# Kernel optimization log

Measured on AMD Instinct MI355X. Metric: run time of the kernel, lower is better.

Reference implementation:

```python
"""Interleaved hybrid decoder trunk: 4 pre-norm residual layers alternating
differential softmax attention (layers 0, 2) and HGRN2 gated linear recurrence
with state expansion (layers 1, 3). Every layer is followed by a dense SwiGLU FFN.
One final RMSNorm.

Inputs:
  x          (BATCH, SEQ, D_MODEL) float32 residual stream
  positions  (BATCH, SEQ) int32 absolute token positions (rotary)
  parameters stacked per layer / per mixer-layer (see setup_inputs)
Output:
  (BATCH, SEQ, D_MODEL)
"""
import math
import jax, jax.numpy as jnp
from jax import lax

D_MODEL = 1024
BATCH = 16
SEQ = 4096
DEPTH = 4

N_MIXERS = 2
N_ATTN_LAYERS = (DEPTH + 1) // 2
N_HGRN_LAYERS = DEPTH // 2

ATTN_HEADS = 8
ATTN_HEAD_DIM = 64
ATTN_V_DIM = 2 * ATTN_HEAD_DIM
ROPE_THETA = 10000.0
Q_BLOCK = 128
SUBLN_EPS = 1e-5
LAMBDA_STD = 0.1

HG_HEADS = 8
HG_KEY_DIM = D_MODEL // HG_HEADS
HG_VAL_DIM = D_MODEL // HG_HEADS
CHUNK = 16
GNORM_EPS = 1e-6

FFN_HIDDEN = ((8 * D_MODEL // 3 + 255) // 256) * 256
NORM_EPS = 1e-6
MAX_POS_OFFSET = 1024


F32 = jnp.float32


def rms_norm(x, w, eps=NORM_EPS):
    xf = x.astype(F32)
    y = xf * lax.rsqrt(jnp.mean(xf * xf, axis=-1, keepdims=True) + eps)
    return (y * w.astype(F32)).astype(x.dtype)


def rope_tables(positions):
    inv_freq = 1.0 / (ROPE_THETA ** (jnp.arange(0, ATTN_HEAD_DIM, 2, dtype=F32) / ATTN_HEAD_DIM))
    ang = positions.astype(F32)[..., None] * inv_freq
    return jnp.cos(ang), jnp.sin(ang)


def apply_rope(t, cos, sin):
    tf = t.astype(F32)
    t1, t2 = jnp.split(tf, 2, axis=-1)
    c = cos[:, :, None, None, :]
    s = sin[:, :, None, None, :]
    return jnp.concatenate([t1 * c - t2 * s, t2 * c + t1 * s], axis=-1).astype(t.dtype)


def lambda_init_fn(layer_idx):
    return 0.8 - 0.6 * math.exp(-0.3 * layer_idx)


def diff_attention(h, cos, sin, w_in, w_out, lq1, lk1, lq2, lk2, subln_w, lambda_init):
    B, S, _ = h.shape
    qkv = h @ w_in
    q, k, v = jnp.split(qkv, [D_MODEL, 2 * D_MODEL], axis=-1)
    q = apply_rope(q.reshape(B, S, ATTN_HEADS, 2, ATTN_HEAD_DIM), cos, sin)
    k = apply_rope(k.reshape(B, S, ATTN_HEADS, 2, ATTN_HEAD_DIM), cos, sin)
    v = v.reshape(B, S, ATTN_HEADS, ATTN_V_DIM)
    lam = (jnp.exp(jnp.sum(lq1.astype(F32) * lk1.astype(F32)))
           - jnp.exp(jnp.sum(lq2.astype(F32) * lk2.astype(F32))) + lambda_init)
    scale = ATTN_HEAD_DIM ** -0.5
    n_blk = S // Q_BLOCK
    q_blocks = q.reshape(B, n_blk, Q_BLOCK, ATTN_HEADS, 2, ATTN_HEAD_DIM).transpose(1, 0, 2, 3, 4, 5)
    k_idx = jnp.arange(S)

    def block(args):
        qb, blk = args
        s = jnp.einsum('bqhcd,bkhcd->bhcqk', qb, k).astype(F32) * scale
        q_idx = blk * Q_BLOCK + jnp.arange(Q_BLOCK)
        causal = k_idx[None, :] <= q_idx[:, None]
        s = jnp.where(causal, s, jnp.finfo(F32).min)
        p = jax.nn.softmax(s, axis=-1)
        a = p[:, :, 0] - lam * p[:, :, 1]
        return jnp.einsum('bhqk,bkhe->bqhe', a.astype(v.dtype), v)

    o = lax.map(block, (q_blocks, jnp.arange(n_blk)))
    o = o.transpose(1, 0, 2, 3, 4).reshape(B, S, ATTN_HEADS, ATTN_V_DIM)
    o = rms_norm(o, subln_w, SUBLN_EPS).astype(F32) * (1.0 - lambda_init)
    return o.reshape(B, S, D_MODEL).astype(h.dtype) @ w_out


def hgrn2_mixer(h, w_in, w_out, gnorm_w, lb):
    B, S, _ = h.shape
    n_c = S // CHUNK
    q, fz, i, g = jnp.split(h @ w_in, 4, axis=-1)
    f = lb.astype(F32) + (1.0 - lb.astype(F32)) * jax.nn.sigmoid(fz.astype(F32))
    k = 1.0 - f
    logf = jnp.log(f)

    def to_chunks(t):
        return t.reshape(B, n_c, CHUNK, HG_HEADS, -1).transpose(0, 3, 1, 2, 4)

    qc = to_chunks(jax.nn.silu(q.astype(F32)))
    kc = to_chunks(k)
    vc = to_chunks(i.astype(F32))
    bc = jnp.cumsum(to_chunks(logf), axis=3)

    qd = qc * jnp.exp(bc)
    kd = kc * jnp.exp(-bc)
    causal = jnp.tril(jnp.ones((CHUNK, CHUNK), dtype=bool))
    A = jnp.where(causal, jnp.einsum('bhncK,bhnjK->bhncj', qd, kd), 0.0)
    o_intra = jnp.einsum('bhncj,bhnjv->bhncv', A, vc)

    b_last = bc[:, :, :, -1:, :]
    k_to_end = kc * jnp.exp(b_last - bc)
    chunk_decay = jnp.exp(b_last[:, :, :, 0, :])

    def step(state, xs):
        qd_n, kend_n, v_n, dec_n = xs
        o_n = jnp.einsum('bhcK,bhKv->bhcv', qd_n, state)
        state = dec_n[..., None] * state + jnp.einsum('bhcK,bhcv->bhKv', kend_n, v_n)
        return state, o_n

    xs = (jnp.moveaxis(qd, 2, 0), jnp.moveaxis(k_to_end, 2, 0),
          jnp.moveaxis(vc, 2, 0), jnp.moveaxis(chunk_decay, 2, 0))
    state0 = jnp.zeros((B, HG_HEADS, HG_KEY_DIM, HG_VAL_DIM), F32)
    _, o_inter = lax.scan(step, state0, xs)
    o = o_intra + jnp.moveaxis(o_inter, 0, 2)
    o = o.transpose(0, 2, 3, 1, 4).reshape(B, S, HG_HEADS, HG_VAL_DIM)
    o = rms_norm(o, gnorm_w, GNORM_EPS) * jax.nn.silu(g.astype(F32)).reshape(B, S, HG_HEADS, HG_VAL_DIM)
    return o.reshape(B, S, D_MODEL).astype(h.dtype) @ w_out


def swiglu(h, w_in, w_out):
    gate, up = jnp.split(h @ w_in, 2, axis=-1)
    return (jax.nn.silu(gate) * up) @ w_out


def setup_inputs(seed: int = 0) -> dict:
    key = jax.random.key(seed)
    ks = jax.random.split(key, 20)
    D = D_MODEL
    nrm = lambda k, shape, s: jax.random.normal(k, shape, F32) * s
    x = jax.random.normal(ks[0], (BATCH, SEQ, D), F32)
    start = jax.random.randint(ks[1], (BATCH, 1), 0, MAX_POS_OFFSET, dtype=jnp.int32)
    positions = (start + jnp.arange(SEQ, dtype=jnp.int32)[None, :]).astype(jnp.int32)
    return {
        "x": x,
        "positions": positions,
        "norm_mix_w": 1.0 + nrm(ks[2], (DEPTH, D), 0.02),
        "norm_ffn_w": 1.0 + nrm(ks[3], (DEPTH, D), 0.02),
        "final_norm_w": 1.0 + nrm(ks[4], (D,), 0.02),
        "attn_w_in": nrm(ks[5], (N_ATTN_LAYERS, D, 3 * D), D ** -0.5),
        "attn_w_out": nrm(ks[6], (N_ATTN_LAYERS, D, D), D ** -0.5),
        "attn_lambda_q1": nrm(ks[7], (N_ATTN_LAYERS, ATTN_HEAD_DIM), LAMBDA_STD),
        "attn_lambda_k1": nrm(ks[8], (N_ATTN_LAYERS, ATTN_HEAD_DIM), LAMBDA_STD),
        "attn_lambda_q2": nrm(ks[9], (N_ATTN_LAYERS, ATTN_HEAD_DIM), LAMBDA_STD),
        "attn_lambda_k2": nrm(ks[10], (N_ATTN_LAYERS, ATTN_HEAD_DIM), LAMBDA_STD),
        "attn_subln_w": 1.0 + nrm(ks[11], (N_ATTN_LAYERS, ATTN_V_DIM), 0.02),
        "hgrn_w_in": nrm(ks[12], (N_HGRN_LAYERS, D, 4 * D), D ** -0.5),
        "hgrn_w_out": nrm(ks[13], (N_HGRN_LAYERS, D, D), D ** -0.5),
        "hgrn_gnorm_w": 1.0 + nrm(ks[14], (N_HGRN_LAYERS, HG_VAL_DIM), 0.02),
        "hgrn_lb_param": nrm(ks[15], (DEPTH, D), 0.1),
        "ffn_w_in": nrm(ks[16], (DEPTH, D, 2 * FFN_HIDDEN), D ** -0.5),
        "ffn_w_out": nrm(ks[17], (DEPTH, FFN_HIDDEN, D), FFN_HIDDEN ** -0.5),
    }


def reference(x, positions, norm_mix_w, norm_ffn_w, final_norm_w,
              attn_w_in, attn_w_out, attn_lambda_q1, attn_lambda_k1, attn_lambda_q2, attn_lambda_k2,
              attn_subln_w, hgrn_w_in, hgrn_w_out, hgrn_gnorm_w, hgrn_lb_param,
              ffn_w_in, ffn_w_out):
    cos, sin = rope_tables(positions)
    lbs = jnp.cumsum(jax.nn.softmax(hgrn_lb_param.astype(F32), axis=0), axis=0)
    lbs = lbs - lbs[0:1]
    for i in range(DEPTH):
        h = rms_norm(x, norm_mix_w[i])
        j = i // N_MIXERS
        if i % N_MIXERS == 0:
            y = diff_attention(h, cos, sin, attn_w_in[j], attn_w_out[j],
                               attn_lambda_q1[j], attn_lambda_k1[j], attn_lambda_q2[j], attn_lambda_k2[j],
                               attn_subln_w[j], lambda_init_fn(i))
        else:
            y = hgrn2_mixer(h, hgrn_w_in[j], hgrn_w_out[j], hgrn_gnorm_w[j], lbs[i])
        x = x + y.astype(x.dtype)
        x = x + swiglu(rms_norm(x, norm_ffn_w[i]), ffn_w_in[i], ffn_w_out[i]).astype(x.dtype)
    return rms_norm(x, final_norm_w)
```

## Files before the change

kernel.hip:

```cpp
#include <hip/hip_runtime.h>
#include <hip/hip_bf16.h>
#include <hip/hip_cooperative_groups.h>
#include <cstdio>
#include <cstdint>
namespace cg = cooperative_groups;
#ifndef MK_ATTN128
#define MK_ATTN128 1
#endif
#ifndef MK_FUSE_COMBINE
#define MK_FUSE_COMBINE 1
#endif
#ifndef MK_ATTN_X2
#define MK_ATTN_X2 1
#endif
#ifndef MK_MULTI
#define MK_MULTI 0
#endif
__device__ __forceinline__ int mk_tid() { int t = threadIdx.x; asm volatile("" : "+v"(t)); return t; }
namespace pg8 {
#define PG8_LAS __attribute__((address_space(3)))
typedef unsigned short bf16_t;
typedef short bf16x8 __attribute__((ext_vector_type(8)));
typedef float f32x4 __attribute__((ext_vector_type(4)));
typedef unsigned u32x4 __attribute__((ext_vector_type(4)));
// ... 43 lines not shown
        const int col0 = (colt & 1023) + wc * 32 + 8 * fq, i0 = (wc & 1) * 16 + 4 * fq;
        const float qs = (t == 0) ? QK_C2 : 1.0f;
        float rs8[8]; PG8_LOAD_RS(rs8, ss);
#pragma unroll
        for (int ai = 0; ai < 2; ++ai) {
            f32x4 c01a[4], c23a[4];
            if (t < 2) {
#pragma unroll
                for (int m = 0; m < 4; ++m) { const float* cp = cs + (size_t)(u.pm * BM + ai * HALF + wr * 64 + m * 16 + fr) * 64 + i0 * 2; c01a[m] = *(const f32x4*)cp; c23a[m] = *(const f32x4*)(cp + 4); }
            }
#pragma unroll
            for (int m = 0; m < 4; ++m) {
                const int row = u.pm * BM + ai * HALF + wr * 64 + m * 16 + fr;
                const float rs = rs8[ai * 4 + m];
                f32x4 c01 = {1.f, 0.f, 1.f, 0.f}, c23 = {1.f, 0.f, 1.f, 0.f};
                if (t < 2) { c01 = c01a[m]; c23 = c23a[m]; }
                bf16_t* rowp = base + (size_t)row * 1024 + col0;
#pragma unroll
                for (int bj = 0; bj < 2; ++bj) {
                    f32x4 v0 = acc[ai][bj][m][0] * rs, v1 = acc[ai][bj][m][1] * rs;
                    if (t < 2) {
                        f32x4 w0, w1;
                        w0[0] = v0[0] * c01[0] - v0[1] * c01[1]; w0[1] = v0[1] * c01[0] + v0[0] * c01[1];
                        w0[2] = v0[2] * c01[2] - v0[3] * c01[3]; w0[3] = v0[3] * c01[2] + v0[2] * c01[3];
                        w1[0] = v1[0] * c23[0] - v1[1] * c23[1]; w1[1] = v1[1] * c23[0] + v1[0] * c23[1];
                        w1[2] = v1[2] * c23[2] - v1[3] * c23[3]; w1[3] = v1[3] * c23[2] + v1[2] * c23[3];
                        v0 = w0 * qs; v1 = w1 * qs;
                    }
                    u32x4 w; w.x = cvt_pk_bf16(v0[0], v0[1]); w.y = cvt_pk_bf16(v0[2], v0[3]); w.z = cvt_pk_bf16(v1[0], v1[1]); w.w = cvt_pk_bf16(v1[2], v1[3]);
                    *(u32x4*)(rowp + bj * HALF) = w;
                }
            }
            asm volatile("" ::: "memory");
        }
    }
};
struct EpiHG {
    static constexpr bool PERM = true, AFTER_DRAIN = false;
    bf16_t* P; const PG8_LAS unsigned char* ss; const float* lb;
    __device__ __forceinline__ void operator()(const f32x4 (&acc)[2][2][4][2], const Unit& u, int wr, int wc, int fr, int fq) const {
        const int colt = u.pn * BM, t = colt >> 10;
        bf16_t* base = P + (size_t)t * TSTRIDE;
        const int col0 = (colt & 1023) + wc * 32 + 8 * fq;
        f32x4 lb0[2] = {{0.f, 0.f, 0.f, 0.f}, {0.f, 0.f, 0.f, 0.f}}, lb1[2] = {{0.f, 0.f, 0.f, 0.f}, {0.f, 0.f, 0.f, 0.f}};
        if (t == 1) {
#pragma unroll
            for (int bj = 0; bj < 2; ++bj) { lb0[bj] = *(const f32x4*)(lb + col0 + bj * HALF); lb1[bj] = *(const f32x4*)(lb + col0 + bj * HALF + 4); }
        }
        float rs8[8]; PG8_LOAD_RS(rs8, ss);
#pragma unroll
        for (int ai = 0; ai < 2; ++ai)
#pragma unroll
            for (int m = 0; m < 4; ++m) {
                const int row = u.pm * BM + ai * HALF + wr * 64 + m * 16 + fr;
                const float rs = rs8[ai * 4 + m];
                bf16_t* rowp = base + (size_t)row * 1024 + col0;
#pragma unroll
                for (int bj = 0; bj < 2; ++bj) {
                    f32x4 v0 = acc[ai][bj][m][0] * rs, v1 = acc[ai][bj][m][1] * rs;
                    u32x4 w;
                    if (t == 1) {
#pragma unroll
                        for (int j = 0; j < 4; ++j) {
                            v0[j] = __logf(lb0[bj][j] + (1.0f - lb0[bj][j]) * sigm(v0[j]));
                            v1[j] = __logf(lb1[bj][j] + (1.0f - lb1[bj][j]) * sigm(v1[j]));
                        }
                        w.x = pk_h2(v0[0], v0[1]); w.y = pk_h2(v0[2], v0[3]); w.z = pk_h2(v1[0], v1[1]); w.w = pk_h2(v1[2], v1[3]);
                    } else {
                        if (t != 2) {
#pragma unroll
                            for (int j = 0; j < 4; ++j) { v0[j] = silu(v0[j]); v1[j] = silu(v1[j]); }
                        }
                        w.x = cvt_pk_bf16(v0[0], v0[1]); w.y = cvt_pk_bf16(v0[2], v0[3]); w.z = cvt_pk_bf16(v1[0], v1[1]); w.w = cvt_pk_bf16(v1[2], v1[3]);
                    }
                    *(u32x4*)(rowp + bj * HALF) = w;
                }
            }
    }
};
struct EpiFFN {
    static constexpr bool PERM = true, AFTER_DRAIN = false;
    bf16_t* H; const PG8_LAS unsigned char* ss;
    __device__ __forceinline__ void operator()(const f32x4 (&acc)[2][2][4][2], const Unit& u, int wr, int wc, int fr, int fq) const {
        const int hcol0 = (u.pn * BM + wc * 32 + 8 * fq) >> 1;
        float rs8[8]; PG8_LOAD_RS(rs8, ss);
#pragma unroll
        for (int ai = 0; ai < 2; ++ai)
#pragma unroll
            for (int m = 0; m < 4; ++m) {
                const int row = u.pm * BM + ai * HALF + wr * 64 + m * 16 + fr;
                const float rs = rs8[ai * 4 + m];
                bf16_t* rowp = H + (size_t)row * 2816 + hcol0;
#pragma unroll
                for (int bj = 0; bj < 2; ++bj) {
                    const f32x4 v0 = acc[ai][bj][m][0] * rs, v1 = acc[ai][bj][m][1] * rs;
                    u32x2 w; w.x = cvt_pk_bf16(silu(v0[0]) * v0[1], silu(v0[2]) * v0[3]); w.y = cvt_pk_bf16(silu(v1[0]) * v1[1], silu(v1[2]) * v1[3]);
                    *(u32x2*)(rowp + bj * 64) = w;
                }
            }
    }
};
__device__ __forceinline__ float bfl(unsigned w) { return __builtin_bit_cast(float, w << 16); }
__device__ __forceinline__ float bfh(unsigned w) { return __builtin_bit_cast(float, w & 0xffff0000u); }
struct EpiRes {
    static constexpr bool PERM = true, AFTER_DRAIN = false;
    bf16_t* xn; float* ssn;
    __device__ __forceinline__ void operator()(const f32x4 (&acc)[2][2][4][2], const Unit& u, int wr, int wc, int fr, int fq) const {
        const int col0 = u.pn * BM + wc * 32 + 8 * fq;
#pragma unroll
        for (int ai = 0; ai < 2; ++ai) {
            u32x4 bres[4][2];
#pragma unroll
            for (int m = 0; m < 4; ++m)
#pragma unroll
                for (int bj = 0; bj < 2; ++bj) bres[m][bj] = *(const u32x4*)(xn + (size_t)(u.pm * BM + ai * HALF + wr * 64 + m * 16 + fr) * 1024 + col0 + bj * HALF);
#pragma unroll
            for (int m = 0; m < 4; ++m) {
                const int row = u.pm * BM + ai * HALF + wr * 64 + m * 16 + fr;
                bf16_t* rowp = xn + (size_t)row * 1024 + col0;
                float s = 0.f;
#pragma unroll
                for (int bj = 0; bj < 2; ++bj) {
                    const u32x4 b = bres[m][bj];
                    const f32x4 v0 = acc[ai][bj][m][0] + (f32x4){bfl(b.x), bfh(b.x), bfl(b.y), bfh(b.y)}, v1 = acc[ai][bj][m][1] + (f32x4){bfl(b.z), bfh(b.z), bfl(b.w), bfh(b.w)};
                    u32x4 w; w.x = cvt_pk_bf16(v0[0], v0[1]); w.y = cvt_pk_bf16(v0[2], v0[3]); w.z = cvt_pk_bf16(v1[0], v1[1]); w.w = cvt_pk_bf16(v1[2], v1[3]);
                    *(u32x4*)(rowp + bj * HALF) = w;
                    s += (bfl(w.x) * bfl(w.x) + bfh(w.x) * bfh(w.x)) + (bfl(w.y) * bfl(w.y) + bfh(w.y) * bfh(w.y));
                    s += (bfl(w.z) * bfl(w.z) + bfh(w.z) * bfh(w.z)) + (bfl(w.w) * bfl(w.w) + bfh(w.w) * bfh(w.w));
                }
                s += __shfl_xor(s, 16); s += __shfl_xor(s, 32);
                if (fq == 0) ssn[(size_t)row * 16 + u.pn * 4 + wc] = s;
            }
        }
    }
};
}
namespace pg8 {
template <class Epi, class Sched, bool ALIGN_EPI = false, bool SP2 = false>
__device__ __forceinline__ void gemm_phase(PG8_LAS unsigned char* lds, const Gemm g, const Sched& S, const Epi& E) {
    const int tid = mk_tid(), wid = __builtin_amdgcn_readfirstlane(tid >> 6), lane = tid & 63, wr = wid >> 2, wc = wid & 3, fr = lane & 15, fq = lane >> 4;
    const int K = g.K, nt = K / BK;
    unsigned voffA[2], voffB[2];
#pragma unroll
    for (int i = 0; i < 2; ++i) { int R, C; stage_rc(tid * 16 + i * 8192, R, C); const int Rb = Epi::PERM ? ((R & ~31) + perm32(R & 31)) : R;
        voffA[i] = (unsigned)(R * K + C) * 2u; voffB[i] = (unsigned)(Rb * K + C) * 2u; }
    const size_t kstep = (size_t)(BK * 2);
    const size_t hstep = (size_t)HALF * K * 2;
    const size_t tstep = 2 * hstep;
    const unsigned ldsw = (unsigned)wid * 1024u;
    const int aoff = lds_byte(wr * 64 + fr, fq * 8), boff = lds_byte(wc * 32 + fr, fq * 8);
#define PG8_SA(b, h) (((b) * 2 + (h)) * HTB)
#define PG8_SB(b, h) ((4 + (b) * 2 + (h)) * HTB)
#define PG8_STAGE(bufoff, gbase, voff) do { _Pragma("unroll") for (int _i = 0; _i < 2; ++_i) \
        __builtin_amdgcn_global_load_lds((const unsigned*)((const char*)(gbase) + (voff)[_i]), (PG8_LAS unsigned*)(lds + (bufoff) + ldsw + _i * 8192), 16, 0, 0); } while (0)
#define PG8_LDA(dst, b, h) do { _Pragma("unroll") for (int m = 0; m < 4; ++m) _Pragma("unroll") for (int k = 0; k < 2; ++k) dst[m][k] = *(const PG8_LAS bf16x8*)(lds + PG8_SA(b, h) + aoff + m * 2048 + k * 1024); } while (0)
#define PG8_LDB(dst, b, h) do { _Pragma("unroll") for (int n = 0; n < 2; ++n) _Pragma("unroll") for (int k = 0; k < 2; ++k) dst[n][k] = *(const PG8_LAS bf16x8*)(lds + PG8_SB(b, h) + boff + n * 2048 + k * 1024); } while (0)
#define PG8_MMA(ai, bj, At, Bt) do { __builtin_amdgcn_s_setprio(1); _Pragma("unroll") for (int m = 0; m < 4; ++m) _Pragma("unroll") for (int n = 0; n < 2; ++n) _Pragma("unroll") for (int k = 0; k < 2; ++k) \
        acc[ai][bj][m][n] = __builtin_amdgcn_mfma_f32_16x16x32_bf16(Bt[n][k], At[m][k], acc[ai][bj][m][n], 0, 0, 0); __builtin_amdgcn_s_setprio(0); } while (0)
#define PG8_WAIT_V(n) asm volatile("s_waitcnt vmcnt(" #n ")" ::: "memory")
#define PG8_WAIT_L(n) asm volatile("s_waitcnt lgkmcnt(" #n ")" ::: "memory")
#define PG8_BAR __builtin_amdgcn_s_barrier()
#define PG8_SCHED __builtin_amdgcn_sched_barrier(0)
    Unit cur, nxt; int ui = 0;
    if (!S.next(0, cur)) return;
    f32x4 acc[2][2][4][2];
#pragma unroll
    for (int a = 0; a < 2; ++a)
#pragma unroll
        for (int b = 0; b < 2; ++b)
#pragma unroll
            for (int m = 0; m < 4; ++m)
#pragma unroll
                for (int n = 0; n < 2; ++n) acc[a][b][m][n] = (f32x4){0.f, 0.f, 0.f, 0.f};
    bf16x8 At[4][2], B0[2][2], B1[2][2];
    const char* cA = (const char*)g.A + (size_t)cur.pm * tstep; const char* cB = (const char*)g.Bt + (size_t)cur.pn * tstep;
    S.a_ready(cur);
    if constexpr (SP2) {
        PG8_STAGE(PG8_SB(0, 0), cB, voffB); PG8_STAGE(PG8_SB(0, 1), cB + hstep, voffB); PG8_STAGE(PG8_SA(0, 0), cA, voffA); PG8_STAGE(PG8_SA(0, 1), cA + hstep, voffA);
        if (wr == 1) PG8_BAR;
        PG8_WAIT_V(2); PG8_BAR;
        PG8_STAGE(PG8_SB(1, 0), cB + kstep, voffB); PG8_STAGE(PG8_SA(1, 0), cA + kstep, voffA); PG8_STAGE(PG8_SB(1, 1), cB + hstep + kstep, voffB);
// ... 524 lines not shown
__device__ __forceinline__ float bf_hi(unsigned w) { return __builtin_bit_cast(float, w & 0xffff0000u); }
__device__ __forceinline__ float h_lo(unsigned w) { h16x2 v = __builtin_bit_cast(h16x2, w); return (float)v[0]; }
__device__ __forceinline__ float h_hi(unsigned w) { h16x2 v = __builtin_bit_cast(h16x2, w); return (float)v[1]; }
__device__ __forceinline__ int crow(int r, int hi) { return (r & 3) + 8 * (r >> 2) + 4 * hi; }

#define XB_TMO      128
#define XB_XCNT(j)  (256  + 64 * (j))
#define XB_XSUB(j)  (1280 + 64 * (j))
#define XB_XGEN(j)  (2304 + 64 * (j))
#define XB_TOP      3328
#define XB_TOPGEN   3392
#define XCD_BAR_WORDS 3456
#define XB_SPIN_CAP (1u << 18)

__device__ __forceinline__ unsigned xb_ld(unsigned* p)              { return __hip_atomic_load(p, __ATOMIC_RELAXED, __HIP_MEMORY_SCOPE_AGENT); }
__device__ __forceinline__ unsigned xb_add(unsigned* p, unsigned v) { return __hip_atomic_fetch_add(p, v, __ATOMIC_RELAXED, __HIP_MEMORY_SCOPE_AGENT); }
__device__ __forceinline__ unsigned xb_xcc_id() { return (unsigned)__builtin_amdgcn_s_getreg((3 << 11) | 20) & 0xFu; }
#define XB_SPIN(cond, bar) do { unsigned _sp = 0; while (cond) { __builtin_amdgcn_s_sleep(1); \
    if ((++_sp & 255u) == 0u) { if (xb_ld(&(bar)[XB_TMO])) break; if (_sp > XB_SPIN_CAP) { atomicAdd(&(bar)[XB_TMO], 1u); break; } } } } while (0)

struct XcdBarrier {
    unsigned* bar; unsigned x;
    volatile LAS unsigned* st;
};

__device__ __forceinline__ XcdBarrier xcd_barrier_post(unsigned* bar, volatile LAS unsigned* st) {
    XcdBarrier b; b.bar = bar; b.x = xb_xcc_id(); b.st = st;
    if (threadIdx.x == 0) (void)xb_add(&bar[XB_XCNT(b.x)], 1u);
    return b;
}
__device__ __forceinline__ void xcd_barrier_complete(unsigned* bar, unsigned x, unsigned& nloc, unsigned& nx) {
    const unsigned G = gridDim.x * gridDim.y * gridDim.z;
    unsigned sum, cnt, mine, sp = 0u;
    for (;;) {
        sum = 0u; cnt = 0u; mine = 0u;
#pragma unroll
        for (unsigned j = 0; j < 16; ++j) { const unsigned c = xb_ld(&bar[XB_XCNT(j)]); sum += c; cnt += (c > 0u) ? 1u : 0u; mine = (j == x) ? c : mine; }
        if (sum == G) break;
        __builtin_amdgcn_s_sleep(1);
        if ((++sp & 255u) == 0u) { if (xb_ld(&bar[XB_TMO])) break; if (sp > XB_SPIN_CAP) { atomicAdd(&bar[XB_TMO], 1u); break; } }
    }
    nloc = mine > 0u ? mine : 1u; nx = cnt > 0u ? cnt : 1u;
}

__device__ __forceinline__ void xcd_barrier(const XcdBarrier& b) {
    asm volatile("s_waitcnt vmcnt(0)" ::: "memory");
    __syncthreads();
    if (threadIdx.x == 0) {
        unsigned* bar = b.bar;
        __builtin_amdgcn_s_waitcnt(0);
        unsigned nloc = b.st[0], nx = b.st[1];
        if (nloc == 0u) { xcd_barrier_complete(bar, b.x, nloc, nx); b.st[0] = nloc; b.st[1] = nx; }
        const unsigned old = xb_add(&bar[XB_XSUB(b.x)], 1u);
        const unsigned gen = old / nloc;
        if (old + 1u == (gen + 1u) * nloc) {
            __builtin_amdgcn_fence(__ATOMIC_RELEASE, "agent");
            asm volatile("s_waitcnt vmcnt(0)" ::: "memory");
            const unsigned og = xb_add(&bar[XB_TOP], 1u);
            const unsigned tg = og / nx;
            if (og + 1u == (tg + 1u) * nx) xb_add(&bar[XB_TOPGEN], 1u);
            else XB_SPIN(xb_ld(&bar[XB_TOPGEN]) == tg, bar);
            __builtin_amdgcn_fence(__ATOMIC_ACQUIRE, "agent");
            xb_add(&bar[XB_XGEN(b.x)], 1u);
            asm volatile("s_waitcnt vmcnt(0)" ::: "memory");
        } else {
            XB_SPIN(xb_ld(&bar[XB_XGEN(b.x)]) == gen, bar);
            __builtin_amdgcn_fence(__ATOMIC_ACQUIRE, "agent");
            asm volatile("s_waitcnt vmcnt(0)" ::: "memory");
        }
    }
    __syncthreads();
}

__device__ __forceinline__ int srccol(int mode, int vc) {
    if (mode == 1) { if (vc < 2048) { const int w = vc & 63; return (vc & ~63) + (w >> 1) + 32 * (w & 1); } return vc; }
    if (mode == 2) return (vc & 1) * FF + (vc >> 1);
    return vc;
}
__device__ __forceinline__ void conv_matrix(const float* W, int K, int N, bf16* WT, int mode, const float* nw, LAS float* scr, int gw, int ngw, int lane) {
    const int nblk = N / 32, nitems = (K / 64) * nblk;
    const int c4 = lane & 7, kr = lane >> 3;
    for (int item = gw; item < nitems; item += ngw) {
        const int kb = item / nblk, nb = item % nblk, k0 = 64 * kb, n0 = 32 * nb;
        const bool inter = (mode == 2) || (mode == 1 && n0 < 2048);
        int sc, vl0, vst;
        if (inter) { const int e = c4 >> 2, i0 = 4 * (c4 & 3);
            sc = (mode == 2) ? e * FF + (n0 >> 1) + i0 : (n0 & ~63) + ((n0 & 63) >> 1) + 32 * e + i0;
            vl0 = 2 * i0 + e; vst = 2; }
        else { sc = n0 + 4 * c4; vl0 = 4 * c4; vst = 1; }
#pragma unroll
        for (int i = 0; i < 8; ++i) { const int kk = kr + 8 * i; f32x4 v = *(const f32x4*)(W + (size_t)(k0 + kk) * N + sc); if (nw) v = v * nw[k0 + kk];
            LAS float* d = scr + kk * 33 + vl0; d[0] = v.x; d[vst] = v.y; d[2 * vst] = v.z; d[3 * vst] = v.w; }
        asm volatile("s_waitcnt lgkmcnt(0)" ::: "memory");
        const int c = lane & 7;
#pragma unroll
        for (int j = 0; j < 4; ++j) { const int n = (lane >> 3) + 8 * j; const LAS float* s = scr + (8 * c) * 33 + n;
            v4u o; o.x = pk2(s[0 * 33], s[1 * 33]); o.y = pk2(s[2 * 33], s[3 * 33]); o.z = pk2(s[4 * 33], s[5 * 33]); o.w = pk2(s[6 * 33], s[7 * 33]);
            *(v4u*)(WT + (size_t)(n0 + n) * K + k0 + 8 * c) = o; }
        asm volatile("s_waitcnt lgkmcnt(0)" ::: "memory");
    }
}
__device__ __forceinline__ float wave_sum(float v) {
#pragma unroll
    for (int o = 1; o < 64; o <<= 1) v += __shfl_xor(v, o);
    return v;
}
__device__ __forceinline__ void p0_prologue(const Params& p, LAS unsigned char* lds, int vcu, int G) {
    const int tid = mk_tid(), lane = tid & 63, wave = __builtin_amdgcn_readfirstlane(tid >> 6);
    LAS float* scr = (LAS float*)(lds + wave * 16384);
    const int gw = vcu * NWAVES + wave, ngw = G * NWAVES;
    unsigned char* ws = p.ws;
    bf16* WB = (bf16*)(ws + WS_W);
    for (int j = 0; j < 2; ++j) {
        conv_matrix(p.in[5] + (size_t)j * D * 3 * D, D, 3 * D, WB + W_AIN + (size_t)j * 3 * D * D, 1, p.in[2] + (2 * j) * D, scr, gw, ngw, lane);
        conv_matrix(p.in[6] + (size_t)j * D * D, D, D, WB + W_AOUT + (size_t)j * D * D, 0, nullptr, scr, gw, ngw, lane);
        conv_matrix(p.in[12] + (size_t)j * D * 4 * D, D, 4 * D, WB + W_HIN + (size_t)j * 4 * D * D, 0, p.in[2] + (2 * j + 1) * D, scr, gw, ngw, lane);
        conv_matrix(p.in[13] + (size_t)j * D * D, D, D, WB + W_HOUT + (size_t)j * D * D, 0, nullptr, scr, gw, ngw, lane);
    }
    for (int l = 0; l < 4; ++l) {
        conv_matrix(p.in[16] + (size_t)l * D * 2 * FF, D, 2 * FF, WB + W_FIN + (size_t)l * 2 * FF * D, 2, p.in[3] + l * D, scr, gw, ngw, lane);
        conv_matrix(p.in[17] + (size_t)l * FF * D, FF, D, WB + W_FOUT + (size_t)l * D * FF, 0, nullptr, scr, gw, ngw, lane);
    }
    { const float* x = p.in[0]; bf16* XN = (bf16*)(ws + WS_XN); float* ss0 = (float*)(ws + WS_SS);
      for (int m = gw; m < TOK; m += ngw) {
          const f32x4* xr = (const f32x4*)(x + (size_t)m * D) + lane; f32x4 v[4]; float s = 0.f;
#pragma unroll
          for (int j = 0; j < 4; ++j) { v[j] = xr[64 * j]; s += (v[j].x * v[j].x + v[j].y * v[j].y) + (v[j].z * v[j].z + v[j].w * v[j].w); }
          s = wave_sum(s);
          v2u* o8 = (v2u*)(XN + (size_t)m * D) + lane;
#pragma unroll
          for (int j = 0; j < 4; ++j) { v2u w; w.x = pk2(v[j].x, v[j].y); w.y = pk2(v[j].z, v[j].w); o8[64 * j] = w; }
          if (lane < 16) ss0[(size_t)m * 16 + lane] = (lane == 0) ? s : 0.f;
      } }
    { const int* pos = (const int*)p.in[1]; float* cs = (float*)(ws + WS_CS); const int gt = vcu * NTHR + tid, ngt = G * NTHR;
      for (int idx = gt; idx < TOK * 32; idx += ngt) {
          const int t = idx >> 5, i = idx & 31;
          const double a = (double)pos[t] * INVF[i];
          const double k = __builtin_rint(a * 0.15915494309189535);
          double r = __builtin_fma(-k, 6.283185307179586, a); r = __builtin_fma(-k, 2.4492935982947064e-16, r);
          const float rf = (float)r;
          cs[2 * (size_t)idx] = cosf(rf); cs[2 * (size_t)idx + 1] = sinf(rf);
      } }
    if (vcu == 0) {
        float* LB = (float*)(ws + WS_LB);
        for (int c = tid; c < D; c += NTHR) {
            const float* lp = p.in[15]; const float a0 = lp[c], a1 = lp[D + c], a2 = lp[2 * D + c], a3 = lp[3 * D + c];
            const float mx = fmaxf(fmaxf(a0, a1), fmaxf(a2, a3));
            const float e0 = expf(a0 - mx), e1 = expf(a1 - mx), e2 = expf(a2 - mx), e3 = expf(a3 - mx), inv = 1.0f / (e0 + e1 + e2 + e3);
            LB[c] = e1 * inv; LB[D + c] = (e1 + e2 + e3) * inv;
        }
        if (wave == 0) {
            for (int j = 0; j < 2; ++j) {
                const float s1 = wave_sum(p.in[7][j * 64 + lane] * p.in[8][j * 64 + lane]), s2 = wave_sum(p.in[9][j * 64 + lane] * p.in[10][j * 64 + lane]);
                const float li = (j == 0) ? 0.2f : 0.47071301834358416f;
                if (lane == 0) LB[2 * D + j] = expf(s1) - expf(s2) + li;
            }
        }
    }
}

__device__ __forceinline__ void combine_phase(const unsigned short* O0, const unsigned short* O1, bf16* out, const float* subw, float lam, float post, int vcu, int G) {
    const int tid = mk_tid(), lane = tid & 63, gw = vcu * NWAVES + __builtin_amdgcn_readfirstlane(tid >> 6), ngw = G * NWAVES;
    f32x4 w4[4];
#pragma unroll
    for (int j = 0; j < 4; ++j) w4[j] = *(const f32x4*)(subw + ((16 * lane) & 127) + 4 * j);
    for (int m = gw; m < TOK; m += ngw) {
        const v4u* a = (const v4u*)(O0 + (size_t)m * D + 16 * lane); const v4u* b = (const v4u*)(O1 + (size_t)m * D + 16 * lane);
        const v4u a0 = a[0], a1 = a[1], b0 = b[0], b1 = b[1];
        float d[16];
#pragma unroll
        for (int j = 0; j < 4; ++j) { d[2 * j] = h_lo(a0[j]) - lam * h_lo(b0[j]); d[2 * j + 1] = h_hi(a0[j]) - lam * h_hi(b0[j]);
                                      d[8 + 2 * j] = h_lo(a1[j]) - lam * h_lo(b1[j]); d[9 + 2 * j] = h_hi(a1[j]) - lam * h_hi(b1[j]); }
// ... 120 lines not shown
            float e = __expf(off), qd[8], kd[8], ke[8];
#pragma unroll
            for (int i = 0; i < 8; ++i) {
                e *= f[i];
                const float inv = __builtin_amdgcn_rcpf(e);
                const float k = 1.0f - f[i];
                qd[i] = bf_lo(rq[i]) * e; kd[i] = k * inv; ke[i] = k * (eb * inv);
            }
            v4u w;
            w.x = pk2(qd[0], qd[1]); w.y = pk2(qd[2], qd[3]); w.z = pk2(qd[4], qd[5]); w.w = pk2(qd[6], qd[7]); *(LAS v4u*)(QDT + ch * 32 + tg * 8) = w;
            w.x = pk2(kd[0], kd[1]); w.y = pk2(kd[2], kd[3]); w.z = pk2(kd[4], kd[5]); w.w = pk2(kd[6], kd[7]); *(LAS v4u*)(KDT + ch * 32 + tg * 8) = w;
            w.x = pk2(ke[0], ke[1]); w.y = pk2(ke[2], ke[3]); w.z = pk2(ke[4], ke[5]); w.w = pk2(ke[6], ke[7]); *(LAS v4u*)(KET + ch * KTP + tg * 8) = w;
            if (tg == 0) DEC[ch] = eb;
        }
        if (tid < 256) {
#pragma unroll
            for (int j = 0; j < 4; ++j) { VT[(vcg * 8 + 2 * j) * KTP + vtok] = (unsigned short)(rv[j] & 0xffffu); VT[(vcg * 8 + 2 * j + 1) * KTP + vtok] = (unsigned short)(rv[j] >> 16); }
        }
        if (n + 1 < NCH) {
#pragma unroll
            for (int i = 0; i < 8; ++i) { rq[i] = gq[(size_t)(n + 1) * CEL + (size_t)i * D]; rl[i] = gl[(size_t)(n + 1) * CEL + (size_t)i * D]; }
            if (tid < 256) rv = gv[(size_t)(n + 1) * CSTEP];
        }
        if (n > 0) SC_STORE_O(n - 1);
        LBAR();
        {
            f32x16 sT;
#pragma unroll
            for (int r = 0; r < 16; ++r) sT[r] = 0.f;
#pragma unroll
            for (int s = 0; s < 2; ++s) {
                const bf16x8 a = SC_TRF(KDT + (kb * 2 + s) * 512);
                const bf16x8 bq = SC_TRF(QDT + (kb * 2 + s) * 512);
                sT = __builtin_amdgcn_mfma_f32_32x32x16_bf16(a, bq, sT, 0, 0, 0);
            }
#pragma unroll
            for (int r = 0; r < 16; ++r) { if (crow(r, hi) > n32) sT[r] = 0.f; }
            f32x16 oT;
#pragma unroll
            for (int r = 0; r < 16; ++r) oT[r] = 0.f;
#pragma unroll
            for (int s = 0; s < 2; ++s) {
                v4u bsw; bsw.x = pk2(sT[8 * s + 0], sT[8 * s + 1]); bsw.y = pk2(sT[8 * s + 2], sT[8 * s + 3]); bsw.z = pk2(sT[8 * s + 4], sT[8 * s + 5]); bsw.w = pk2(sT[8 * s + 6], sT[8 * s + 7]);
                const v2u vlo = *(const LAS v2u*)(VT + (vb * 32 + n32) * KTP + 16 * s + 4 * hi), vhi = *(const LAS v2u*)(VT + (vb * 32 + n32) * KTP + 16 * s + 8 + 4 * hi);
                const v4u avw = {vlo.x, vlo.y, vhi.x, vhi.y};
                oT = __builtin_amdgcn_mfma_f32_32x32x16_bf16(__builtin_bit_cast(bf16x8, avw), __builtin_bit_cast(bf16x8, bsw), oT, 0, 0, 0);
                v4u asw; asw.x = pk2(st[8 * s + 0], st[8 * s + 1]); asw.y = pk2(st[8 * s + 2], st[8 * s + 3]); asw.z = pk2(st[8 * s + 4], st[8 * s + 5]); asw.w = pk2(st[8 * s + 6], st[8 * s + 7]);
                const bf16x8 bqp = SC_TRF(QDT + (kb * 2 + s) * 512);
                oT = __builtin_amdgcn_mfma_f32_32x32x16_bf16(__builtin_bit_cast(bf16x8, asw), bqp, oT, 0, 0, 0);
            }
#pragma unroll
            for (int r = 0; r < 16; r += 2) OPH[wid * 512 + (crow(r, hi) >> 1) * 32 + n32] = pk2(oT[r], oT[r + 1]);
#pragma unroll
            for (int r = 0; r < 16; ++r) st[r] *= DEC[kb * 32 + crow(r, hi)];
#pragma unroll
            for (int s = 0; s < 2; ++s) {
                const bf16x8 a = *(const LAS bf16x8*)(KET + (kb * 32 + n32) * KTP + 16 * s + 8 * hi);
                const bf16x8 bv = *(const LAS bf16x8*)(VT + (vb * 32 + n32) * KTP + 16 * s + 8 * hi);
                st = __builtin_amdgcn_mfma_f32_32x32x16_bf16(a, bv, st, 0, 0, 0);
            }
        }
        LBAR();
    }
    SC_STORE_O(NCH - 1);
#undef SC_STORE_O
#undef SC_TRF
    LBAR();
}
constexpr int N_PHASES = 26;
__global__ void __launch_bounds__(NTHR, 2) mk_fwd(Params p) {
    extern __shared__ __attribute__((aligned(16))) unsigned char lds_raw[];
    cg::grid_group grid = cg::this_grid();
    LAS unsigned char* lds = (LAS unsigned char*)lds_raw;
    const int G = gridDim.x, bx = blockIdx.x;
    const int vcu = (G % 8 == 0) ? (bx % 8) * (G / 8) + bx / 8 : bx;
    unsigned char* ws = p.ws;
    bf16* WB = (bf16*)(ws + WS_W); bf16* XN = (bf16*)(ws + WS_XN); bf16* P0 = (bf16*)(ws + WS_P);
    bf16* O0 = (bf16*)(ws + WS_O0); bf16* O1 = (bf16*)(ws + WS_O1);
    float* SS = (float*)(ws + WS_SS); const float* LB = (const float*)(ws + WS_LB); const float* CS = (const float*)(ws + WS_CS);
    const int lo = p.ph_lo, hi = p.ph_hi;
#define IN(k) (lo <= (k) && (k) < hi)
#define SEAM(k) do { if (IN(k) && IN((k) + 1)) { if ((k) == 0) grid.sync(); else xcd_barrier(bar); } } while (0)
    { const int t0 = mk_tid(); if (t0 < 64) ((LAS unsigned*)(lds + LDS_MISC))[t0] = 0u; __syncthreads(); }
    XcdBarrier bar; bar.bar = (unsigned*)(ws + WS_BAR); bar.x = 0; bar.st = (volatile LAS unsigned*)(lds + LDS_MISC) + 8;
#if MK_MULTI
    bar = xcd_barrier_post((unsigned*)(ws + WS_BAR), (volatile LAS unsigned*)(lds + LDS_MISC) + 8);
#else
    if (bx == 0) { const int t0 = mk_tid(); for (int u = t0; u < (int)(BAR_BYTES / 4); u += NTHR) ((unsigned*)(ws + WS_BAR))[u] = 0u; }
#endif
#ifndef SKIP_P0
    if (IN(0)) p0_prologue(p, lds, vcu, G);
#endif
    SEAM(0);
#if !MK_MULTI
    bar = xcd_barrier_post((unsigned*)(ws + WS_BAR), (volatile LAS unsigned*)(lds + LDS_MISC) + 8);
#endif
    LAS unsigned char* RSL = lds + LDS_MISC + 256;
#define RS_PREPASS(S_) do { const int t_ = mk_tid(); pg8::Unit u_; int last_ = -1, ns_ = 0; for (int i_ = 0; (S_).next(i_, u_); ++i_) { if (u_.pm != last_) { last_ = u_.pm; \
        if (t_ < 256) ((LAS float*)(RSL + 256))[ns_ * 256 + t_] = pg8::row_rstd(ss_in, u_.pm * 256 + t_, 1e-6f); if (t_ == 0) RSL[u_.pm] = (unsigned char)ns_; ++ns_; } } \
        asm volatile("s_waitcnt vmcnt(0) lgkmcnt(0)" ::: "memory"); __syncthreads(); } while (0)
#pragma unroll 1
    for (int hl = 0; hl < 8; ++hl) {
        const int L = hl >> 1, pb = 1 + 6 * L, j = L >> 1;
        const float* ss_in = SS + (size_t)(hl & 1) * SS_SLOT; float* ss_out = SS + (size_t)((hl + 1) & 1) * SS_SLOT;
        const bf16* Aop; const bf16* Bop; int Kop, pg4;
        if ((hl & 1) == 0) {
            pg4 = pb + 3; Kop = D;
            if ((L & 1) == 0) {
                Aop = P0; Bop = WB + W_AOUT + (size_t)j * D * D;
#ifndef SKIP_G1
                if (IN(pb)) { pg8::Gemm g{XN, WB + W_AIN + (size_t)j * 3 * D * D, TOK, 3 * D, D}; pg8::StaticOrder S; S.init(TOK, 3 * D, G, bx);
                    RS_PREPASS(S); pg8::EpiQKV E{P0, RSL, CS};
                    pg8::gemm_phase<pg8::EpiQKV, pg8::StaticOrder, true, true>(lds, g, S, E); }
#endif
                SEAM(pb);
#ifndef SKIP_ATTN
                if (IN(pb + 1)) {
                    const attn_body::bf16* Q = (const attn_body::bf16*)P0; const attn_body::bf16* K = (const attn_body::bf16*)(P0 + pg8::TSTRIDE); const attn_body::bf16* V = (const attn_body::bf16*)(P0 + 2 * pg8::TSTRIDE);
#if MK_ATTN128
                    const int ngrp = G >> 3, grp = vcu >> 3, sq = vcu & 7, per = (BATCH * 16) / ngrp;
                    for (int it = 0; it < per; ++it) {
                        const int pu = grp * per + it, b = pu >> 4, uu = pu & 15, h = uu >> 1, c = uu & 1;
                        attn_body::bf16* O = (attn_body::bf16*)(c ? O1 : O0);
                        for (int half = 0; half < 2; ++half) {
                            const int qb = half ? sq : 15 - sq;
#if MK_ATTN_X2
                            attn_body::attn128x2_unit<8>(b, (h * 2 + c) * 64, h * 128, qb, Q, K, V, O, (char*)lds_raw);
#else
                            attn_body::attn128_unit<8>(b, (h * 2 + c) * 64, h * 128, qb, Q, K, V, O, (char*)lds_raw);
#endif
                        }
#if MK_FUSE_COMBINE
                        if (c == 1) {
                            asm volatile("s_waitcnt vmcnt(0)" ::: "memory"); __syncthreads();
                            for (int half = 0; half < 2; ++half)
                                combine_block((const unsigned short*)O0, (const unsigned short*)O1, P0, p.in[11] + j * 128, LB[2 * D + j], (j == 0) ? 0.8f : (1.0f - 0.47071301834358416f), (size_t)b * SEQ + (size_t)(half ? sq : 15 - sq) * 256, h * 128);
                        }
#endif
                    }
                }
#else
                    const int ngrp = G >> 3, grp = vcu >> 3, sq = vcu & 7, per = (BATCH * 32) / ngrp;
                    for (int it = 0; it < per; ++it) {
                        const int pu = grp * per + it, b = pu >> 5, uu = pu & 31, h = uu >> 2, c = (uu >> 1) & 1, vh = uu & 1;
                        attn_body::bf16* O = (attn_body::bf16*)(c ? O1 : O0);
                        for (int half = 0; half < 2; ++half) {
                            const int qb = half ? sq : 15 - sq;
                            attn_body::attn_unit<8>(b, (h * 2 + c) * 64, h * 128 + vh * 64, qb, Q, K, V, O, (char*)lds_raw);
                        }
                    }
                }
#endif
#endif
                SEAM(pb + 1);
#if !(MK_ATTN128 && MK_FUSE_COMBINE)
                if (IN(pb + 2)) combine_phase((const unsigned short*)O0, (const unsigned short*)O1, P0, p.in[11] + j * 128, LB[2 * D + j], (j == 0) ? 0.8f : (1.0f - 0.47071301834358416f), vcu, G);
                SEAM(pb + 2);
#endif
            } else {
                Aop = O0; Bop = WB + W_HOUT + (size_t)j * D * D;
#ifndef SKIP_G2
                if (IN(pb)) { pg8::Gemm g{XN, WB + W_HIN + (size_t)j * 4 * D * D, TOK, 4 * D, D}; pg8::StaticOrder S; S.init(TOK, 4 * D, G, bx);
                    RS_PREPASS(S); pg8::EpiHG E{P0, RSL, LB + j * D};
                    pg8::gemm_phase<pg8::EpiHG, pg8::StaticOrder, true, true>(lds, g, S, E); }
#endif
                SEAM(pb);
#ifndef SKIP_SCAN
                if (IN(pb + 1)) { for (int item = vcu; item < BATCH * 8 * 2; item += G) scan_item(lds, P0, (const unsigned short*)(P0 + pg8::TSTRIDE), P0 + 2 * pg8::TSTRIDE, O0, item); }
#endif
                SEAM(pb + 1);
                if (IN(pb + 2)) gnorm_phase(O0, P0 + 3 * pg8::TSTRIDE, p.in[14] + j * 128, vcu, G);
                SEAM(pb + 2);
            }
        } else {
            pg4 = pb + 5; Kop = FF; Aop = P0; Bop = WB + W_FOUT + (size_t)L * D * FF;
#ifndef SKIP_G3
            if (IN(pb + 4)) { pg8::Gemm g{XN, WB + W_FIN + (size_t)L * 2 * FF * D, TOK, 2 * FF, D}; pg8::StaticOrder S; S.init(TOK, 2 * FF, G, bx);
                RS_PREPASS(S); pg8::EpiFFN E{P0, RSL};
                pg8::gemm_phase<pg8::EpiFFN, pg8::StaticOrder, true, true>(lds, g, S, E); }
#endif
            SEAM(pb + 4);
        }
#ifndef SKIP_G4
        if (IN(pg4)) { pg8::Gemm g{Aop, Bop, TOK, D, Kop}; pg8::StaticOrder S; S.init(TOK, D, G, bx);
            pg8::EpiRes E{XN, ss_out};
            pg8::gemm_phase<pg8::EpiRes, pg8::StaticOrder, true, true>(lds, g, S, E); }
#endif
        SEAM(pg4);
    }
    if (IN(25)) final_phase(XN, p.out, SS, p.in[4], vcu, G);
#undef IN
#undef SEAM
}

extern "C" void kernel_launch(void* const* d_in, const int* in_sizes, int n_in, void* d_out, int out_size, void* d_ws, size_t ws_size, hipStream_t stream) {
    static int grid = 0;
    if (grid == 0) {
        if (n_in != 18 || out_size != TOK * D || ws_size < WS_END) { fprintf(stderr, "kernel_launch: unexpected shapes (n_in %d out %d ws %zu)\n", n_in, out_size, ws_size); grid = -1; return; }
        int dev = 0, cus = 0, per_cu = 0;
        hipGetDevice(&dev); hipDeviceGetAttribute(&cus, hipDeviceAttributeMultiprocessorCount, dev);
        if (hipFuncSetAttribute((const void*)mk_fwd, hipFuncAttributeMaxDynamicSharedMemorySize, LDS_BYTES) != hipSuccess) { fprintf(stderr, "kernel_launch: hipFuncSetAttribute failed\n"); grid = -1; return; }
        if (hipOccupancyMaxActiveBlocksPerMultiprocessor(&per_cu, (const void*)mk_fwd, NTHR, LDS_BYTES) != hipSuccess || per_cu < 1) { fprintf(stderr, "kernel_launch: occupancy query says %d\n", per_cu); per_cu = 1; }
        (void)hipGetLastError();
        grid = cus * 1;
        if (grid > 256) grid = 256;
    }
    if (grid < 0) return;
#if MK_MULTI
    (void)hipMemsetAsync((char*)d_ws + WS_BAR, 0, BAR_BYTES, stream);
#endif
    Params a{};
    for (int i = 0; i < 18; ++i) a.in[i] = (const float*)d_in[i];
    a.out = (float*)d_out; a.ws = (unsigned char*)d_ws;
#if MK_MULTI
    for (int ph = 0; ph < N_PHASES; ++ph) { a.ph_lo = ph; a.ph_hi = ph + 1; hipLaunchKernelGGL(mk_fwd, dim3(grid), dim3(NTHR), LDS_BYTES, stream, a); }
#else
    a.ph_lo = 0; a.ph_hi = N_PHASES;
    void* args[] = {&a};
    hipError_t e = hipLaunchCooperativeKernel((const void*)mk_fwd, dim3(grid), dim3(NTHR), args, LDS_BYTES, stream);
    if (e != hipSuccess) fprintf(stderr, "cooperative launch failed: %s (grid %d)\n", hipGetErrorString(e), grid);
#endif
}
```

Before: 10.04 ms.

## Block-interleave FFN gate/up weights and zero barrier state via host memset

The FFN input weight conversion now lays out gate and up columns in alternating 128-wide blocks instead of interleaving them element by element. The SwiGLU epilogue can then pair gate and up values from separate accumulator tiles and write one 16-byte store per row instead of two 8-byte stores. Barrier memory is now cleared with a hipMemsetAsync before launch instead of by block 0 inside the kernel, and the barrier is set up before the prologue rather than after the first grid sync. This adds a memset call per launch and relies on the new column permutation matching the epilogue's tile mapping.

```diff
diff --git a/kernel.hip b/kernel.hip
--- a/kernel.hip
+++ b/kernel.hip
@@ -149,7 +149,7 @@
     static constexpr bool PERM = true, AFTER_DRAIN = false;
     bf16_t* H; const PG8_LAS unsigned char* ss;
     __device__ __forceinline__ void operator()(const f32x4 (&acc)[2][2][4][2], const Unit& u, int wr, int wc, int fr, int fq) const {
-        const int hcol0 = (u.pn * BM + wc * 32 + 8 * fq) >> 1;
+        const int hcol0 = u.pn * HALF + wc * 32 + 8 * fq;
         float rs8[8]; PG8_LOAD_RS(rs8, ss);
 #pragma unroll
         for (int ai = 0; ai < 2; ++ai)
@@ -157,13 +157,10 @@
             for (int m = 0; m < 4; ++m) {
                 const int row = u.pm * BM + ai * HALF + wr * 64 + m * 16 + fr;
                 const float rs = rs8[ai * 4 + m];
-                bf16_t* rowp = H + (size_t)row * 2816 + hcol0;
-#pragma unroll
-                for (int bj = 0; bj < 2; ++bj) {
-                    const f32x4 v0 = acc[ai][bj][m][0] * rs, v1 = acc[ai][bj][m][1] * rs;
-                    u32x2 w; w.x = cvt_pk_bf16(silu(v0[0]) * v0[1], silu(v0[2]) * v0[3]); w.y = cvt_pk_bf16(silu(v1[0]) * v1[1], silu(v1[2]) * v1[3]);
-                    *(u32x2*)(rowp + bj * 64) = w;
-                }
+                const f32x4 g0 = acc[ai][0][m][0] * rs, g1 = acc[ai][0][m][1] * rs, u0 = acc[ai][1][m][0] * rs, u1 = acc[ai][1][m][1] * rs;
+                u32x4 w; w.x = cvt_pk_bf16(silu(g0[0]) * u0[0], silu(g0[1]) * u0[1]); w.y = cvt_pk_bf16(silu(g0[2]) * u0[2], silu(g0[3]) * u0[3]);
+                w.z = cvt_pk_bf16(silu(g1[0]) * u1[0], silu(g1[1]) * u1[1]); w.w = cvt_pk_bf16(silu(g1[2]) * u1[2], silu(g1[3]) * u1[3]);
+                *(u32x4*)(H + (size_t)row * 2816 + hcol0) = w;
             }
     }
 };
@@ -854,12 +851,12 @@
     const int c4 = lane & 7, kr = lane >> 3;
     for (int item = gw; item < nitems; item += ngw) {
         const int kb = item / nblk, nb = item % nblk, k0 = 64 * kb, n0 = 32 * nb;
-        const bool inter = (mode == 2) || (mode == 1 && n0 < 2048);
+        const bool inter = (mode == 1 && n0 < 2048);
         int sc, vl0, vst;
         if (inter) { const int e = c4 >> 2, i0 = 4 * (c4 & 3);
-            sc = (mode == 2) ? e * FF + (n0 >> 1) + i0 : (n0 & ~63) + ((n0 & 63) >> 1) + 32 * e + i0;
+            sc = (n0 & ~63) + ((n0 & 63) >> 1) + 32 * e + i0;
             vl0 = 2 * i0 + e; vst = 2; }
-        else { sc = n0 + 4 * c4; vl0 = 4 * c4; vst = 1; }
+        else { sc = ((mode == 2) ? ((n0 >> 7) & 1) * FF + 128 * (n0 >> 8) + (n0 & 127) : n0) + 4 * c4; vl0 = 4 * c4; vst = 1; }
 #pragma unroll
         for (int i = 0; i < 8; ++i) { const int kk = kr + 8 * i; f32x4 v = *(const f32x4*)(W + (size_t)(k0 + kk) * N + sc); if (nw) v = v * nw[k0 + kk];
             LAS float* d = scr + kk * 33 + vl0; d[0] = v.x; d[vst] = v.y; d[2 * vst] = v.z; d[3 * vst] = v.w; }
@@ -1146,19 +1143,11 @@
 #define IN(k) (lo <= (k) && (k) < hi)
 #define SEAM(k) do { if (IN(k) && IN((k) + 1)) { if ((k) == 0) grid.sync(); else xcd_barrier(bar); } } while (0)
     { const int t0 = mk_tid(); if (t0 < 64) ((LAS unsigned*)(lds + LDS_MISC))[t0] = 0u; __syncthreads(); }
-    XcdBarrier bar; bar.bar = (unsigned*)(ws + WS_BAR); bar.x = 0; bar.st = (volatile LAS unsigned*)(lds + LDS_MISC) + 8;
-#if MK_MULTI
-    bar = xcd_barrier_post((unsigned*)(ws + WS_BAR), (volatile LAS unsigned*)(lds + LDS_MISC) + 8);
-#else
-    if (bx == 0) { const int t0 = mk_tid(); for (int u = t0; u < (int)(BAR_BYTES / 4); u += NTHR) ((unsigned*)(ws + WS_BAR))[u] = 0u; }
-#endif
+    XcdBarrier bar = xcd_barrier_post((unsigned*)(ws + WS_BAR), (volatile LAS unsigned*)(lds + LDS_MISC) + 8);
 #ifndef SKIP_P0
     if (IN(0)) p0_prologue(p, lds, vcu, G);
 #endif
     SEAM(0);
-#if !MK_MULTI
-    bar = xcd_barrier_post((unsigned*)(ws + WS_BAR), (volatile LAS unsigned*)(lds + LDS_MISC) + 8);
-#endif
     LAS unsigned char* RSL = lds + LDS_MISC + 256;
 #define RS_PREPASS(S_) do { const int t_ = mk_tid(); pg8::Unit u_; int last_ = -1, ns_ = 0; for (int i_ = 0; (S_).next(i_, u_); ++i_) { if (u_.pm != last_) { last_ = u_.pm; \
         if (t_ < 256) ((LAS float*)(RSL + 256))[ns_ * 256 + t_] = pg8::row_rstd(ss_in, u_.pm * 256 + t_, 1e-6f); if (t_ == 0) RSL[u_.pm] = (unsigned char)ns_; ++ns_; } } \
@@ -1270,9 +1259,7 @@
         if (grid > 256) grid = 256;
     }
     if (grid < 0) return;
-#if MK_MULTI
     (void)hipMemsetAsync((char*)d_ws + WS_BAR, 0, BAR_BYTES, stream);
-#endif
     Params a{};
     for (int i = 0; i < 18; ++i) a.in[i] = (const float*)d_in[i];
     a.out = (float*)d_out; a.ws = (unsigned char*)d_ws;
```

After: 9.936 ms (median of 2 runs). No clear change (-1.0%).
